# Performance work log

Hardware: AMD Instinct MI355X
Metric: run time of the kernel (lower is better)

Reference implementation:

```python
"""Hybrid conditioned decoder trunk: 2 layers, each = [adaLN-modulated RMSNorm -> parallel token mixers
(chunked causal gMLP spatial gating || sliding-window GQA with attention sinks and partial rotary),
per-channel sigmoid-gated merge, one output projection] + [adaLN-modulated RMSNorm -> gated MLP with
causal depthwise conv], plain residual adds with adaLN gates, final RMSNorm.

Inputs:  x (BATCH, SEQ, D_MODEL) float32, c (BATCH, D_MODEL) float32, positions (BATCH, SEQ) int32,
         per-layer parameters stacked on a leading DEPTH axis.
Output:  (BATCH, SEQ, D_MODEL).
"""
import jax, jax.numpy as jnp
from jax import lax

D_MODEL = 1024
BATCH = 4
SEQ = 4096
DEPTH = 2

N_Q_HEADS = 16
N_KV_HEADS = 2
HEAD_DIM = 64
Q_PER_KV = N_Q_HEADS // N_KV_HEADS
WINDOW = 128
ATTN_BLOCK = 128
ROPE_THETA = 500000.0
ROT_DIM = HEAD_DIM // 4
SGU_WIDTH = 1024
SGU_GROUPS = 8
SGU_GROUP_DIM = SGU_WIDTH // SGU_GROUPS
SGU_CHUNK = 128
FFN_DIM = 2816
CONV_WIDTH = 3
NORM_EPS = 1e-6

Q_END = N_Q_HEADS * HEAD_DIM
K_END = Q_END + N_KV_HEADS * HEAD_DIM
V_END = K_END + N_KV_HEADS * HEAD_DIM
Z_END = V_END + 2 * SGU_WIDTH
IN_COLS = Z_END + 2 * D_MODEL


def rms_norm(x, w):
    xf = x.astype(jnp.float32)
    y = xf * lax.rsqrt(jnp.mean(xf * xf, axis=-1, keepdims=True) + NORM_EPS)
    return (y * w.astype(jnp.float32)).astype(x.dtype)


def layer_norm(x, w, b):
    xf = x.astype(jnp.float32)
    mu = jnp.mean(xf, axis=-1, keepdims=True)
    var = jnp.mean(jnp.square(xf - mu), axis=-1, keepdims=True)
    y = (xf - mu) * lax.rsqrt(var + NORM_EPS)
    return (y * w.astype(jnp.float32) + b.astype(jnp.float32)).astype(x.dtype)


def rope_tables(positions, dtype):
    inv_freq = ROPE_THETA ** (-jnp.arange(0, ROT_DIM, 2, dtype=jnp.float32) / ROT_DIM)
    ang = positions.astype(jnp.float32)[..., None] * inv_freq
    return jnp.cos(ang)[:, :, None, :].astype(dtype), jnp.sin(ang)[:, :, None, :].astype(dtype)


def apply_partial_rope(x, cos, sin):
    half = ROT_DIM // 2
    x1, x2, xp = x[..., :half], x[..., half:ROT_DIM], x[..., ROT_DIM:]
    return jnp.concatenate([x1 * cos - x2 * sin, x2 * cos + x1 * sin, xp], axis=-1)


def sliding_window_attention(q, k, v, sinks):
    B, S = q.shape[0], q.shape[1]
    nb = S // ATTN_BLOCK
    qb = q.reshape(B, nb, ATTN_BLOCK, N_KV_HEADS, Q_PER_KV, HEAD_DIM)
    kb = k.reshape(B, nb, ATTN_BLOCK, N_KV_HEADS, HEAD_DIM)
    vb = v.reshape(B, nb, ATTN_BLOCK, N_KV_HEADS, HEAD_DIM)
    pad = ((0, 0), (1, 0), (0, 0), (0, 0), (0, 0))
    k_band = jnp.concatenate([jnp.pad(kb[:, :-1], pad), kb], axis=2)
    v_band = jnp.concatenate([jnp.pad(vb[:, :-1], pad), vb], axis=2)
    scores = jnp.einsum('bnqhgd,bnkhd->bnhgqk', qb, k_band).astype(jnp.float32) * (HEAD_DIM ** -0.5)
    i = jnp.arange(ATTN_BLOCK)[:, None]
    j = jnp.arange(2 * ATTN_BLOCK)[None, :]
    band = (j > i + ATTN_BLOCK - WINDOW) & (j <= i + ATTN_BLOCK)
    exists = (jnp.arange(nb)[:, None, None] > 0) | (j >= ATTN_BLOCK)[None]
    mask = (band[None] & exists)[None, :, None, None]
    scores = jnp.where(mask, scores, -jnp.inf)
    sink = sinks.astype(jnp.float32).reshape(N_KV_HEADS, Q_PER_KV)[None, None, :, :, None, None]
    m = jnp.maximum(jnp.max(scores, axis=-1, keepdims=True), sink)
    p = jnp.exp(scores - m)
    denom = jnp.sum(p, axis=-1, keepdims=True) + jnp.exp(sink - m)
    out = jnp.einsum('bnhgqk,bnkhd->bnqhgd', (p / denom).astype(v.dtype), v_band)
    return out.reshape(B, S, N_Q_HEADS * HEAD_DIM)


def spatial_gating(z, ln_w, ln_b, w_s, b_s):
    B, S = z.shape[0], z.shape[1]
    u, v = jnp.split(z, 2, axis=-1)
    v = layer_norm(v, ln_w, ln_b)
    vb = v.reshape(B, S // SGU_CHUNK, SGU_CHUNK, SGU_GROUPS, SGU_GROUP_DIM)
    causal = jnp.tril(jnp.ones((SGU_CHUNK, SGU_CHUNK), dtype=bool))
    w = jnp.where(causal[None], w_s, jnp.zeros_like(w_s))
    f = jnp.einsum('gts,bnsgc->bntgc', w, vb) + b_s.T[None, None, :, :, None]
    return u * f.reshape(B, S, SGU_WIDTH)


def conv_ffn(h, w_gate, w_up, conv_w, conv_b, w_down):
    a = h @ w_gate
    S = a.shape[1]
    a_pad = jnp.pad(a, ((0, 0), (CONV_WIDTH - 1, 0), (0, 0)))
    a = conv_b + sum(conv_w[k] * a_pad[:, k:k + S] for k in range(CONV_WIDTH))
    return (jax.nn.silu(a) * (h @ w_up)) @ w_down


def setup_inputs(seed: int = 0) -> dict:
    key = jax.random.key(seed)
    ks = jax.random.split(key, 24)
    L, D = DEPTH, D_MODEL
    nrm = lambda k, shape, s: jax.random.normal(k, shape, jnp.float32) * s
    offsets = jax.random.randint(ks[2], (BATCH, 1), 0, 2048, dtype=jnp.int32)
    return {
        "x": nrm(ks[0], (BATCH, SEQ, D), 1.0),
        "c": nrm(ks[1], (BATCH, D), 1.0),
        "positions": offsets + jnp.arange(SEQ, dtype=jnp.int32)[None, :],
        "ada_w": nrm(ks[3], (L, D, 6 * D), D ** -0.5),
        "ada_b": nrm(ks[4], (L, 6 * D), 0.02),
        "norm1_w": 1.0 + nrm(ks[5], (L, D), 0.05),
        "w_in": nrm(ks[6], (L, D, IN_COLS), D ** -0.5),
        "attn_sinks": nrm(ks[7], (L, N_Q_HEADS), 0.5),
        "sgu_ln_w": 1.0 + nrm(ks[8], (L, SGU_WIDTH), 0.05),
        "sgu_ln_b": nrm(ks[9], (L, SGU_WIDTH), 0.02),
        "sgu_w": nrm(ks[10], (L, SGU_GROUPS, SGU_CHUNK, SGU_CHUNK), SGU_CHUNK ** -0.5),
        "sgu_b": 1.0 + nrm(ks[11], (L, SGU_GROUPS, SGU_CHUNK), 0.05),
        "proj_a": nrm(ks[12], (L, SGU_WIDTH, D), SGU_WIDTH ** -0.5),
        "proj_b": nrm(ks[13], (L, N_Q_HEADS * HEAD_DIM, D), (N_Q_HEADS * HEAD_DIM) ** -0.5),
        "w_out": nrm(ks[14], (L, D, D), D ** -0.5),
        "norm2_w": 1.0 + nrm(ks[15], (L, D), 0.05),
        "ffn_w_gate": nrm(ks[16], (L, D, FFN_DIM), D ** -0.5),
        "ffn_w_up": nrm(ks[17], (L, D, FFN_DIM), D ** -0.5),
        "ffn_conv_w": nrm(ks[18], (L, CONV_WIDTH, FFN_DIM), CONV_WIDTH ** -0.5),
        "ffn_conv_b": nrm(ks[19], (L, FFN_DIM), 0.01),
        "ffn_w_down": nrm(ks[20], (L, FFN_DIM, D), FFN_DIM ** -0.5),
        "final_norm_w": 1.0 + nrm(ks[21], (D,), 0.05),
    }


def reference(x, c, positions, ada_w, ada_b, norm1_w, w_in, attn_sinks, sgu_ln_w, sgu_ln_b, sgu_w, sgu_b,
              proj_a, proj_b, w_out, norm2_w, ffn_w_gate, ffn_w_up, ffn_conv_w, ffn_conv_b, ffn_w_down,
              final_norm_w):
    B, S = x.shape[0], x.shape[1]
    cos, sin = rope_tables(positions, x.dtype)
    c_act = jax.nn.silu(c)
    for l in range(DEPTH):
        mod = (c_act @ ada_w[l] + ada_b[l])[:, None, :]
        sh1, sc1, g1, sh2, sc2, g2 = jnp.split(mod, 6, axis=-1)
        h = rms_norm(x, norm1_w[l]) * (1 + sc1) + sh1
        proj = h @ w_in[l]
        q, k, v, z, gates = jnp.split(proj, [Q_END, K_END, V_END, Z_END], axis=-1)
        q = apply_partial_rope(q.reshape(B, S, N_Q_HEADS, HEAD_DIM), cos, sin)
        k = apply_partial_rope(k.reshape(B, S, N_KV_HEADS, HEAD_DIM), cos, sin)
        v = v.reshape(B, S, N_KV_HEADS, HEAD_DIM)
        y_attn = sliding_window_attention(q, k, v, attn_sinks[l])
        y_sgu = spatial_gating(jax.nn.gelu(z, approximate=False), sgu_ln_w[l], sgu_ln_b[l], sgu_w[l], sgu_b[l])
        gate_a, gate_b = jnp.split(jax.nn.sigmoid(gates), 2, axis=-1)
        merged = gate_a * (y_sgu @ proj_a[l]) + gate_b * (y_attn @ proj_b[l])
        x = x + g1 * (merged @ w_out[l])
        h2 = rms_norm(x, norm2_w[l]) * (1 + sc2) + sh2
        x = x + g2 * conv_ffn(h2, ffn_w_gate[l], ffn_w_up[l], ffn_conv_w[l], ffn_conv_b[l], ffn_w_down[l])
    return rms_norm(x, final_norm_w)
```

## Files before the change

kernel.hip:

```cpp
#include <hip/hip_runtime.h>
#include <hip/hip_cooperative_groups.h>
#include <cstdio>
#include <cstdint>
#include <cmath>
#include <type_traits>
namespace cg = cooperative_groups;
namespace pg8 {
#define PG8_LAS __attribute__((address_space(3)))
typedef unsigned short bf16_t;
typedef short bf16x8 __attribute__((ext_vector_type(8)));
typedef float f32x4 __attribute__((ext_vector_type(4)));
typedef unsigned u32x4 __attribute__((ext_vector_type(4)));
constexpr int BM = 256, BK = 64, HALF = 128, HTB = HALF * BK * 2  , STAGE_BYTES = 8 * HTB, NXCD = 8, WGM = 8;

__host__ __device__ __forceinline__ int lds_byte(int r, int c) { const int st = (r >> 4) * 2 + (c >> 5), rr = r & 15, cc = c & 31, ob = rr * 64 + cc * 2; return st * 1024 + (ob ^ (((ob >> 9) & 1) << 5)); }
__host__ __device__ __forceinline__ void stage_rc(int b, int& R, int& C) { const int st = b / 1024, sb = b % 1024, swz = sb ^ (((sb >> 9) & 1) << 5); R = (st >> 1) * 16 + swz / 64; C = (st & 1) * 32 + (swz % 64) / 2; }
__host__ __device__ __forceinline__ int perm32(int rho) { const int n = rho >> 4, i = rho & 15; return 8 * (i >> 2) + 4 * n + (i & 3); }

struct Unit { int pm, pn; };
struct Gemm { const bf16_t* A; const bf16_t* Bt; int M, N, K; int a_div; size_t a_sel; };

struct StaticOrder {
    int nM, nN, nwg, G, c;
    __host__ __device__ void init(int M, int N, int G_, int c_) { nM = M / BM; nN = N / BM; nwg = nM * nN; G = G_; c = c_; }
// ... 131 lines not shown
            PG8_BAR; PG8_WAIT_L(0); PG8_MMA(1, 0, At, B0); PG8_BAR; PG8_SCHED;
            PG8_STAGE(PG8_SB(1, 1), b3 + hstep, voffB);
            PG8_WAIT_V(6); PG8_BAR; PG8_MMA(1, 1, At, B1); PG8_BAR;
            }
        }
        if constexpr (ALIGN_EPI) { if (wr == 0) PG8_BAR; }
        if constexpr (!Epi::AFTER_DRAIN) { E(acc, cur, wr, wc, fr, fq); S.done(cur); }
        if (!has_next) break;
#pragma unroll
        for (int a = 0; a < 2; ++a)
#pragma unroll
            for (int b = 0; b < 2; ++b)
#pragma unroll
                for (int m = 0; m < 4; ++m)
#pragma unroll
                    for (int n = 0; n < 2; ++n) acc[a][b][m][n] = (f32x4){0.f, 0.f, 0.f, 0.f};
        cur = nxt; cA = nA; cB = nB; ++ui;
        if constexpr (ALIGN_EPI) { if (wr == 1) PG8_BAR; }
    }
    PG8_WAIT_V(0);
    if constexpr (!ALIGN_EPI) { if (wr == 0) PG8_BAR; }
    PG8_BAR;
    if constexpr (Epi::AFTER_DRAIN) { E.fused(acc, cur, wr, wc, fr, fq, lds, wid, lane); S.done(cur); }
#undef PG8_SA
#undef PG8_SB
#undef PG8_STAGE
#undef PG8_LDA
#undef PG8_LDB
#undef PG8_MMA
#undef PG8_WAIT_V
#undef PG8_WAIT_L
#undef PG8_BAR
#undef PG8_SCHED
}
}
namespace pg8 {
__device__ __forceinline__ float bf_lo(unsigned w) { return __uint_as_float(w << 16); }
__device__ __forceinline__ float bf_hi(unsigned w) { return __uint_as_float(w & 0xffff0000u); }
__device__ __forceinline__ float sigm(float v) { return __builtin_amdgcn_rcpf(1.0f + __expf(-v)); }
__device__ __forceinline__ u32x4 pack8(f32x4 v0, f32x4 v1) { u32x4 w; w.x = cvt_pk_bf16(v0[0], v0[1]); w.y = cvt_pk_bf16(v0[2], v0[3]); w.z = cvt_pk_bf16(v1[0], v1[1]); w.w = cvt_pk_bf16(v1[2], v1[3]); return w; }

struct EpiInProj {
    static constexpr bool PERM = true, AFTER_DRAIN = false;
    bf16_t *Q, *Kb, *Vb, *U, *VS, *GA, *GB; const float* rope;
    __device__ __forceinline__ void operator()(const f32x4 (&acc)[2][2][4][2], const Unit& u, int wr, int wc, int fr, int fq) const {
        const int pn = u.pn, row0 = u.pm * BM + wr * 64 + fr, cl = wc * 32 + 8 * fq;
        int kind, ldc; bf16_t *b0, *b1;
        if (pn < 4)       { kind = 0; ldc = 1024; b0 = Q + pn * 256 + cl; b1 = b0 + 128; }
        else if (pn == 4) { kind = 1; ldc = 128;  b0 = Kb + cl; b1 = Vb + cl; }
        else if (pn < 9)  { kind = 2; ldc = 1024; b0 = U + (pn - 5) * 256 + cl; b1 = b0 + 128; }
        else if (pn < 13) { kind = 2; ldc = 1024; b0 = VS + (pn - 9) * 256 + cl; b1 = b0 + 128; }
        else if (pn < 17) { kind = 3; ldc = 1024; b0 = GA + (pn - 13) * 256 + cl; b1 = b0 + 128; }
        else              { kind = 3; ldc = 1024; b0 = GB + (pn - 17) * 256 + cl; b1 = b0 + 128; }
        const bool ropelane = ((wc & 1) == 0) && (fq < 2);
        const float sgn = (fq == 0) ? -1.f : 1.f;
#pragma unroll
        for (int ai = 0; ai < 2; ++ai)
#pragma unroll
            for (int m = 0; m < 4; ++m) {
                const int row = row0 + ai * HALF + m * 16;
                f32x4 c0 = {1.f, 1.f, 1.f, 1.f}, c1 = c0, s0 = {0.f, 0.f, 0.f, 0.f}, s1 = s0;
                if (kind <= 1 && ropelane) { const f32x4* rp = (const f32x4*)(rope + (size_t)row * 16); c0 = rp[0]; c1 = rp[1]; s0 = rp[2]; s1 = rp[3]; }
#pragma unroll
                for (int bj = 0; bj < 2; ++bj) {
                    f32x4 v0 = acc[ai][bj][m][0], v1 = acc[ai][bj][m][1];
                    if (kind == 0 || (kind == 1 && bj == 0)) {
                        f32x4 p0, p1;
#pragma unroll
                        for (int i = 0; i < 4; ++i) { p0[i] = __shfl_xor(v0[i], 16); p1[i] = __shfl_xor(v1[i], 16); }
                        v0 = v0 * c0 + (p0 * s0) * sgn; v1 = v1 * c1 + (p1 * s1) * sgn;
                        if (kind == 0) { v0 = v0 * 0.125f; v1 = v1 * 0.125f; }
                    } else if (kind == 2) {
                        f32x2 a = gelu_pk((f32x2){v0[0], v0[1]}), b = gelu_pk((f32x2){v0[2], v0[3]}), c = gelu_pk((f32x2){v1[0], v1[1]}), d = gelu_pk((f32x2){v1[2], v1[3]});
                        v0 = (f32x4){a.x, a.y, b.x, b.y}; v1 = (f32x4){c.x, c.y, d.x, d.y};
                    } else if (kind == 3) {
#pragma unroll
                        for (int i = 0; i < 4; ++i) { v0[i] = sigm(v0[i]); v1[i] = sigm(v1[i]); }
                    }
                    *(u32x4*)((bj ? b1 : b0) + (size_t)row * ldc) = pack8(v0, v1);
                }
            }
    }
};
struct EpiGateMul {
    static constexpr bool PERM = true, AFTER_DRAIN = false;
    bf16_t* T; const bf16_t *GA, *GB;
    __device__ __forceinline__ void operator()(const f32x4 (&acc)[2][2][4][2], const Unit& u, int wr, int wc, int fr, int fq) const {
        const int pn = u.pn, row0 = u.pm * BM + wr * 64 + fr, cl = wc * 32 + 8 * fq;
        const bf16_t* G = (pn < 4 ? GB : GA) + (pn & 3) * 256 + cl; bf16_t* O = T + pn * 256 + cl;
#pragma unroll
        for (int ai = 0; ai < 2; ++ai)
#pragma unroll
            for (int m = 0; m < 4; ++m) {
                const int row = row0 + ai * HALF + m * 16;
#pragma unroll
                for (int bj = 0; bj < 2; ++bj) {
                    const u32x4 g = *(const u32x4*)(G + (size_t)row * 1024 + bj * HALF);
                    const f32x4 g0 = {bf_lo(g.x), bf_hi(g.x), bf_lo(g.y), bf_hi(g.y)}, g1 = {bf_lo(g.z), bf_hi(g.z), bf_lo(g.w), bf_hi(g.w)};
                    *(u32x4*)(O + (size_t)row * 2048 + bj * HALF) = pack8(acc[ai][bj][m][0] * g0, acc[ai][bj][m][1] * g1);
                }
            }
    }
};
struct EpiResid {
    static constexpr bool PERM = false, AFTER_DRAIN = false;
    const float* xin; float* out; const float* g;
    __device__ __forceinline__ void operator()(const f32x4 (&acc)[2][2][4][2], const Unit& u, int wr, int wc, int fr, int fq) const {
        const int row0 = u.pm * BM + wr * 64 + fr, col0 = u.pn * BM + wc * 32 + 4 * fq, b = u.pm >> 4;
        f32x4 gv[2][2];
#pragma unroll
        for (int bj = 0; bj < 2; ++bj)
#pragma unroll
            for (int n = 0; n < 2; ++n) gv[bj][n] = *(const f32x4*)(g + (size_t)b * 6144 + col0 + bj * HALF + n * 16);
#pragma unroll
        for (int ai = 0; ai < 2; ++ai)
#pragma unroll
            for (int m = 0; m < 4; ++m) {
                const size_t off = (size_t)(row0 + ai * HALF + m * 16) * 1024 + col0;
#pragma unroll
                for (int bj = 0; bj < 2; ++bj)
#pragma unroll
                    for (int n = 0; n < 2; ++n) { const f32x4 x = *(const f32x4*)(xin + off + bj * HALF + n * 16); *(f32x4*)(out + off + bj * HALF + n * 16) = x + gv[bj][n] * acc[ai][bj][m][n]; }
            }
    }
};
__device__ __forceinline__ float dpp_ctl_shl15(float v) { return __int_as_float(__builtin_amdgcn_update_dpp(0, __float_as_int(v), 0x10F, 0xF, 0xF, false)); }
__device__ __forceinline__ float dpp_ctl_shl14(float v) { return __int_as_float(__builtin_amdgcn_update_dpp(0, __float_as_int(v), 0x10E, 0xF, 0xF, false)); }
__device__ __forceinline__ float dpp_ctl_shr1(float old, float v) { return __int_as_float(__builtin_amdgcn_update_dpp(__float_as_int(old), __float_as_int(v), 0x111, 0xF, 0xF, false)); }
__device__ __forceinline__ float dpp_ctl_shr2(float old, float v) { return __int_as_float(__builtin_amdgcn_update_dpp(__float_as_int(old), __float_as_int(v), 0x112, 0xF, 0xF, false)); }
struct EpiGUConv {
    static constexpr bool PERM = true, AFTER_DRAIN = false;
    bf16_t* ACT; float *RAWA, *RAWU, *TAILA; const float *cw, *cb; PG8_LAS unsigned char* xch;
    __device__ __forceinline__ void operator()(const f32x4 (&acc)[2][2][4][2], const Unit& u, int wr, int wc, int fr, int fq) const {
        const int cl = wc * 32 + 8 * fq, f0 = u.pn * 128 + cl;
        PG8_LAS float* X = (PG8_LAS float*)xch;
        if (fr >= 14) {
#pragma unroll
            for (int ai = 0; ai < 2; ++ai) { PG8_LAS float* p = X + ((ai * 2 + wr) * 2 + (fr - 14)) * 128 + cl; *(PG8_LAS f32x4*)p = acc[ai][0][3][0]; *(PG8_LAS f32x4*)(p + 4) = acc[ai][0][3][1]; }
            if (wr == 1) { float* t = TAILA + ((size_t)u.pm * 2 + (fr - 14)) * 2816 + f0; *(f32x4*)t = acc[1][0][3][0]; *(f32x4*)(t + 4) = acc[1][0][3][1]; }
        }
        if (wr == 0 && fr < 2) { const size_t o = ((size_t)u.pm * 2 + fr) * 2816 + f0;
            *(f32x4*)(RAWA + o) = acc[0][0][0][0]; *(f32x4*)(RAWA + o + 4) = acc[0][0][0][1]; *(f32x4*)(RAWU + o) = acc[0][1][0][0]; *(f32x4*)(RAWU + o + 4) = acc[0][1][0][1]; }
        asm volatile("s_waitcnt lgkmcnt(0)" ::: "memory"); __builtin_amdgcn_s_barrier(); asm volatile("" ::: "memory");
        f32x4 k0[2], k1[2], k2[2], kb[2];
#pragma unroll
        for (int n = 0; n < 2; ++n) { k0[n] = *(const f32x4*)(cw + f0 + 4 * n); k1[n] = *(const f32x4*)(cw + 2816 + f0 + 4 * n); k2[n] = *(const f32x4*)(cw + 2 * 2816 + f0 + 4 * n); kb[n] = *(const f32x4*)(cb + f0 + 4 * n); }
        const int row0 = u.pm * BM + wr * 64 + fr;
#pragma unroll
        for (int ai = 0; ai < 2; ++ai) {
            f32x4 P[2] = {{0.f, 0.f, 0.f, 0.f}, {0.f, 0.f, 0.f, 0.f}};
            if (!(ai == 0 && wr == 0) && fr >= 14) { const int pai = (wr == 1) ? ai : ai - 1, pwr = (wr == 1) ? 0 : 1;
                const PG8_LAS float* p = X + ((pai * 2 + pwr) * 2 + (fr - 14)) * 128 + cl; P[0] = *(const PG8_LAS f32x4*)p; P[1] = *(const PG8_LAS f32x4*)(p + 4); }
#pragma unroll
            for (int m = 0; m < 4; ++m) {
                f32x4 r[2];
#pragma unroll
                for (int n = 0; n < 2; ++n)
#pragma unroll
                    for (int i = 0; i < 4; ++i) {
                        const float cur = acc[ai][0][m][n][i], prev = (m == 0) ? P[n][i] : acc[ai][0][m == 0 ? 0 : m - 1][n][i];
                        const float p1 = dpp_ctl_shr1(dpp_ctl_shl15(prev), cur), p2 = dpp_ctl_shr2(dpp_ctl_shl14(prev), cur);
                        const float cv = kb[n][i] + k0[n][i] * p2 + k1[n][i] * p1 + k2[n][i] * cur;
                        r[n][i] = cv * sigm(cv) * acc[ai][1][m][n][i];
                    }
                *(u32x4*)(ACT + (size_t)(row0 + ai * HALF + m * 16) * 2816 + f0) = pack8(r[0], r[1]);
            }
        }
    }
};
}
#define LAS __attribute__((address_space(3)))
typedef unsigned short bf16;
typedef unsigned v4u __attribute__((ext_vector_type(4)));
typedef unsigned v2u __attribute__((ext_vector_type(2)));
typedef float f32x4 __attribute__((ext_vector_type(4)));
using pg8::bf_lo; using pg8::bf_hi; using pg8::cvt_pk_bf16;

constexpr int M = 16384, D = 1024, SEQ = 4096, INC = 5376, FF = 2816, NL = 2;
constexpr size_t MiB = 1u << 20;
constexpr size_t WS_MOD = 0, WS_ROPE = 1 * MiB, WS_RAWA = 2 * MiB, WS_RAWU = 3 * MiB + 512 * 1024, WS_TAILA = 5 * MiB;
constexpr size_t WS_W = 8 * MiB, WS_WIN = WS_W, WS_PAB = WS_W + 10 * MiB + 512 * 1024, WS_WO2 = WS_PAB + 4 * MiB, WS_WGU = WS_WO2 + 4 * MiB, WS_WD = WS_WGU + 11 * MiB;
constexpr size_t WS_H = 43 * MiB, WS_VS = 75 * MiB, WS_T = 43 * MiB, WS_Q = 107 * MiB, WS_K = 139 * MiB, WS_V = 143 * MiB, WS_U = 147 * MiB, WS_GA = 179 * MiB, WS_GB = 211 * MiB;
constexpr size_t WS_ACT = 107 * MiB, WS_END = 256 * MiB;
static_assert(WS_WD + (size_t)D * FF * 2 <= WS_H && WS_GB + 32 * MiB <= WS_END && WS_ACT + 88 * MiB <= WS_END && WS_TAILA + 3 * MiB / 2 <= WS_W, "ws map");
constexpr int LDS_BYTES = 147456;
#define LDS_WAIT() asm volatile("s_waitcnt lgkmcnt(0)" ::: "memory")

__device__ __forceinline__ unsigned f2bf(float f) { unsigned u = __builtin_bit_cast(unsigned, f); return (u + 0x7fffu + ((u >> 16) & 1u)) >> 16; }
__device__ __forceinline__ unsigned pk2(float lo, float hi) { return f2bf(lo) | (f2bf(hi) << 16); }
__device__ __forceinline__ float wave_sum(float v) {
#pragma unroll
    for (int o = 1; o < 64; o <<= 1) v += __shfl_xor(v, o);
    return v;
}
__device__ __forceinline__ void tr_item(const float* W, int N, bf16* WT, int dpitch, int koff, int drow0, int k0, int n0, LAS float* scr, int lane) {
#pragma unroll 8
    for (int i = 0; i < 32; ++i) { const int kk = 2 * i + (lane >> 5); scr[kk * 33 + (lane & 31)] = W[(size_t)(k0 + kk) * N + n0 + (lane & 31)]; }
    LDS_WAIT(); asm volatile("" ::: "memory");
    const int c = lane & 7;
#pragma unroll
    for (int j = 0; j < 4; ++j) { const int n = (lane >> 3) + 8 * j; const LAS float* s = scr + (8 * c) * 33 + n;
        v4u o; o.x = pk2(s[0 * 33], s[1 * 33]); o.y = pk2(s[2 * 33], s[3 * 33]); o.z = pk2(s[4 * 33], s[5 * 33]); o.w = pk2(s[6 * 33], s[7 * 33]);
        *(v4u*)(WT + (size_t)(drow0 + n) * dpitch + koff + k0 + 8 * c) = o; }
    LDS_WAIT(); asm volatile("" ::: "memory");
}

typedef short bf16x8_t __attribute__((ext_vector_type(8)));
constexpr int ATT_KP = 144, ATT_VP = 528, ATT_VOFF = 256 * ATT_KP;
constexpr int SGU_STAT = 0, SGU_VT = 1024, SGU_VP = 272, SGU_WREG = 64 * SGU_VP;
static_assert(ATT_VOFF + 64 * ATT_VP <= 131072 && SGU_VT + 8 * SGU_WREG <= LDS_BYTES, "mixer LDS maps");

__device__ __forceinline__ void attn_unit(LAS unsigned char* lds, bf16* Q, const bf16* Kg, const bf16* Vg, const float* snk, int unit, int tid) {
    const int lane = tid & 63, wave = tid >> 6, fr = lane & 15, fq = lane >> 4;
    const int b = unit >> 6, n = (unit >> 1) & 31, h = unit & 1, r0 = b * SEQ + n * 128, hq = 8 * h + wave;
    const v4u zero4 = {0u, 0u, 0u, 0u};
    bf16* qbase = Q + (size_t)(r0 + fr) * 1024 + hq * 64;
    bf16x8_t qf[8][2];
#pragma unroll
    for (int mt = 0; mt < 8; ++mt) { qf[mt][0] = *(const bf16x8_t*)(qbase + (size_t)mt * 16 * 1024 + 8 * fq); qf[mt][1] = *(const bf16x8_t*)(qbase + (size_t)mt * 16 * 1024 + 32 + 8 * fq); }
#pragma unroll
    for (int i = 0; i < 4; ++i) { const int idx = tid + 512 * i, j = idx >> 3, c = idx & 7, p = n * 128 - 128 + j;
        v4u w = zero4; if (p >= 0) w = *(const v4u*)(Kg + (size_t)(b * SEQ + p) * 128 + h * 64 + c * 8);
        *(LAS v4u*)(lds + j * ATT_KP + c * 16) = w; }
#pragma unroll
    for (int i = 0; i < 2; ++i) { const int idx = tid + 512 * i, j = (idx >> 3) * 2, c = idx & 7, p = n * 128 - 128 + j;
        v4u w0 = zero4, w1 = zero4;
        if (p >= 0) { w0 = *(const v4u*)(Vg + (size_t)(b * SEQ + p) * 128 + h * 64 + c * 8); w1 = *(const v4u*)(Vg + (size_t)(b * SEQ + p + 1) * 128 + h * 64 + c * 8); }
        const unsigned A0[4] = {w0.x, w0.y, w0.z, w0.w}, A1[4] = {w1.x, w1.y, w1.z, w1.w};
#pragma unroll
        for (int e = 0; e < 8; ++e) { const unsigned lo = (e & 1) ? (A0[e >> 1] >> 16) : (A0[e >> 1] & 0xffffu), hi = (e & 1) ? (A1[e >> 1] & 0xffff0000u) : (A1[e >> 1] << 16);
            *(LAS unsigned*)(lds + ATT_VOFF + (8 * c + e) * ATT_VP + j * 2) = lo | hi; } }
    __syncthreads();
    const float sink = snk[hq];
    bool lo_ok[4];
#pragma unroll
    for (int i = 0; i < 4; ++i) lo_ok[i] = (4 * fq + i - fr) > 0;
#pragma unroll
    for (int mt = 0; mt < 8; ++mt) {
        f32x4 st[9];
#pragma unroll
        for (int kb = 0; kb < 9; ++kb) { const LAS unsigned char* kp = lds + (16 * (mt + kb) + fr) * ATT_KP + 16 * fq;
            const bf16x8_t k0 = *(const LAS bf16x8_t*)kp, k1 = *(const LAS bf16x8_t*)(kp + 64);
            f32x4 z = {0.f, 0.f, 0.f, 0.f}; z = __builtin_amdgcn_mfma_f32_16x16x32_bf16(k0, qf[mt][0], z, 0, 0, 0); z = __builtin_amdgcn_mfma_f32_16x16x32_bf16(k1, qf[mt][1], z, 0, 0, 0); st[kb] = z; }
        float mx = sink;
#pragma unroll
        for (int kb = 0; kb < 9; ++kb) {
            const bool tile_ok = (n > 0) || (mt + kb >= 8);
#pragma unroll
            for (int i = 0; i < 4; ++i) { const bool ok = tile_ok && (kb == 0 ? lo_ok[i] : (kb == 8 ? !lo_ok[i] : true));
                st[kb][i] = ok ? st[kb][i] : -INFINITY; mx = fmaxf(mx, st[kb][i]); }
        }
        mx = fmaxf(mx, __shfl_xor(mx, 16)); mx = fmaxf(mx, __shfl_xor(mx, 32));
        float ls = 0.f;
#pragma unroll
        for (int kb = 0; kb < 9; ++kb)
#pragma unroll
            for (int i = 0; i < 4; ++i) { const float p = __expf(st[kb][i] - mx); st[kb][i] = p; ls += p; }
        ls += __shfl_xor(ls, 16); ls += __shfl_xor(ls, 32);
        const float inv = 1.f / (ls + __expf(sink - mx));
        f32x4 o[4];
#pragma unroll
        for (int dt = 0; dt < 4; ++dt) o[dt] = (f32x4){0.f, 0.f, 0.f, 0.f};
#pragma unroll
        for (int kp = 0; kp < 5; ++kp) {
            v4u pw; pw.x = cvt_pk_bf16(st[2 * kp][0], st[2 * kp][1]); pw.y = cvt_pk_bf16(st[2 * kp][2], st[2 * kp][3]);
            if (kp < 4) { pw.z = cvt_pk_bf16(st[(2 * kp + 1) % 9][0], st[(2 * kp + 1) % 9][1]); pw.w = cvt_pk_bf16(st[(2 * kp + 1) % 9][2], st[(2 * kp + 1) % 9][3]); } else { pw.z = 0u; pw.w = 0u; }
// ... 129 lines not shown
        if ((++sp & 255u) == 0u) { if (xb_ld(&bar[XB_TMO])) break; if (sp > XB_SPIN_CAP) { atomicAdd(&bar[XB_TMO], 1u); break; } }
    }
    nloc = mine > 0u ? mine : 1u; nx = cnt > 0u ? cnt : 1u;
}

__device__ __forceinline__ void xcd_barrier(const XcdBarrier& b) {
    asm volatile("s_waitcnt vmcnt(0)" ::: "memory");
    __syncthreads();
    if (threadIdx.x == 0) {
        unsigned* bar = b.bar;
        __builtin_amdgcn_s_waitcnt(0);
        unsigned nloc = b.st[0], nx = b.st[1];
        if (nloc == 0u) { xcd_barrier_complete(bar, b.x, nloc, nx); b.st[0] = nloc; b.st[1] = nx; }
        const unsigned old = xb_add(&bar[XB_XSUB(b.x)], 1u);
        const unsigned gen = old / nloc;
        if (old + 1u == (gen + 1u) * nloc) {
            __builtin_amdgcn_fence(__ATOMIC_RELEASE, "agent");
            asm volatile("s_waitcnt vmcnt(0)" ::: "memory");
            const unsigned og = xb_add(&bar[XB_TOP], 1u);
            const unsigned tg = og / nx;
            if (og + 1u == (tg + 1u) * nx) xb_add(&bar[XB_TOPGEN], 1u);
            else XB_SPIN(xb_ld(&bar[XB_TOPGEN]) == tg, bar);
            __builtin_amdgcn_fence(__ATOMIC_ACQUIRE, "agent");
            xb_add(&bar[XB_XGEN(b.x)], 1u);
            asm volatile("s_waitcnt vmcnt(0)" ::: "memory");
        } else {
            XB_SPIN(xb_ld(&bar[XB_XGEN(b.x)]) == gen, bar);
            __builtin_amdgcn_fence(__ATOMIC_ACQUIRE, "agent");
            asm volatile("s_waitcnt vmcnt(0)" ::: "memory");
        }
    }
    __syncthreads();
}

constexpr size_t WS_BAR = 7 * MiB;
constexpr int XST_OFF = LDS_BYTES - 256, XCH_OFF = 131072;
struct Args { const void* in[22]; float* out; unsigned char* ws; float invf[8]; };

__global__ void __launch_bounds__(512, 2) fwd_mega(Args a) {
    extern __shared__ __attribute__((aligned(16))) unsigned char lds_raw[];
    cg::grid_group grid = cg::this_grid();
    LAS unsigned char* lds = (LAS unsigned char*)lds_raw;
    const int tid = threadIdx.x, lane = tid & 63, wave = __builtin_amdgcn_readfirstlane(tid >> 6);
    const int G = gridDim.x, bx = blockIdx.x;
    const int gw = bx * 8 + wave, NGW = G * 8, gtid = bx * 512 + tid, NTH = G * 512;
#define WSP(off) ((bf16*)(a.ws + (off)))
#define INF(k) ((const float*)a.in[k])
    volatile LAS unsigned* xst = (volatile LAS unsigned*)(lds + XST_OFF);
    if (tid < 2) xst[tid] = 0u;
    unsigned* barw = (unsigned*)(a.ws + WS_BAR);
    if (bx == 0) for (int i = tid; i < XCD_BAR_WORDS; i += 512) __hip_atomic_store(barw + i, 0u, __ATOMIC_RELAXED, __HIP_MEMORY_SCOPE_AGENT);
    XcdBarrier bar; bar.bar = barw; bar.x = 0; bar.st = xst;
    {
        float* cs = (float*)lds_raw; float* red = cs + 4096;
        for (int u = bx; u < 192; u += G) {
            const int l = u / 96, cb = u % 96;
            for (int i = tid; i < 4096; i += 512) { const float v = INF(1)[i]; cs[i] = v / (1.f + __expf(-v)); }
            __syncthreads();
            const int kg = tid >> 6, col = tid & 63, j = cb * 64 + col;
            const float* w = INF(3) + (size_t)l * 1024 * 6144 + (size_t)(kg * 128) * 6144 + j;
            float a0 = 0.f, a1 = 0.f, a2 = 0.f, a3 = 0.f;
#pragma unroll 8
            for (int k = 0; k < 128; ++k) { const float wv = w[(size_t)k * 6144]; const int kk = kg * 128 + k; a0 += cs[kk] * wv; a1 += cs[1024 + kk] * wv; a2 += cs[2048 + kk] * wv; a3 += cs[3072 + kk] * wv; }
            red[(kg * 4 + 0) * 64 + col] = a0; red[(kg * 4 + 1) * 64 + col] = a1; red[(kg * 4 + 2) * 64 + col] = a2; red[(kg * 4 + 3) * 64 + col] = a3;
            __syncthreads();
            if (tid < 256) { const int b = tid >> 6, cc = tid & 63; float s = 0.f;
#pragma unroll
                for (int q = 0; q < 8; ++q) s += red[(q * 4 + b) * 64 + cc];
                ((float*)(a.ws + WS_MOD))[(size_t)(l * 4 + b) * 6144 + cb * 64 + cc] = s + INF(4)[l * 6144 + cb * 64 + cc]; }
            __syncthreads();
        }
        for (int row = gtid; row < M; row += NTH) {
            const float p = (float)((const int*)a.in[2])[row];
#pragma unroll
            for (int d = 0; d < 8; ++d) { const float ang = p * a.invf[d]; const double rev = (double)ang * 0.15915494309189535; const float f = (float)(rev - rint(rev));
                ((float*)(a.ws + WS_ROPE))[(size_t)row * 16 + d] = __builtin_amdgcn_cosf(f); ((float*)(a.ws + WS_ROPE))[(size_t)row * 16 + 8 + d] = __builtin_amdgcn_sinf(f); }
        }
    }

    auto layer_body = [&](auto Lc) __attribute__((always_inline)) {
        constexpr int l = decltype(Lc)::value;
        {
            LAS float* scr = (LAS float*)(lds + wave * 16384);
            for (int it0 = gw; it0 < 8960; it0 += NGW) {
                int it = it0;
                if (it < 2688) { const int kb = it / 168, nb = it % 168; tr_item(INF(6) + (size_t)l * D * INC, INC, WSP(WS_WIN), 1024, 0, 32 * nb, 64 * kb, 32 * nb, scr, lane); continue; } it -= 2688;
                if (it < 512) { const int kb = it / 32, nb = it % 32; tr_item(INF(13) + (size_t)l * D * D, D, WSP(WS_PAB), 1024, 0, 32 * nb, 64 * kb, 32 * nb, scr, lane); continue; } it -= 512;
                if (it < 512) { const int kb = it / 32, nb = it % 32; tr_item(INF(12) + (size_t)l * D * D, D, WSP(WS_PAB), 1024, 0, 1024 + 32 * nb, 64 * kb, 32 * nb, scr, lane); continue; } it -= 512;
                if (it < 1024) { const int cp = it / 512, r = it % 512, kb = r / 32, nb = r % 32; tr_item(INF(14) + (size_t)l * D * D, D, WSP(WS_WO2), 2048, cp * 1024, 32 * nb, 64 * kb, 32 * nb, scr, lane); continue; } it -= 1024;
                if (it < 1408) { const int kb = it / 88, nb = it % 88, n0 = 32 * nb; tr_item(INF(16) + (size_t)l * D * FF, FF, WSP(WS_WGU), 1024, 0, (n0 >> 7) * 256 + (n0 & 127), 64 * kb, n0, scr, lane); continue; } it -= 1408;
                if (it < 1408) { const int kb = it / 88, nb = it % 88, n0 = 32 * nb; tr_item(INF(17) + (size_t)l * D * FF, FF, WSP(WS_WGU), 1024, 0, (n0 >> 7) * 256 + 128 + (n0 & 127), 64 * kb, n0, scr, lane); continue; } it -= 1408;
                { const int kb = it / 32, nb = it % 32; tr_item(INF(20) + (size_t)l * FF * D, D, WSP(WS_WD), 2816, 0, 32 * nb, 64 * kb, 32 * nb, scr, lane); }
            }
        }
        if (l == 0) { grid.sync(); bar = xcd_barrier_post(barw, xst); }
        {
            const float* xin = (l == 0) ? INF(0) : a.out; const float* nw = INF(5) + l * D; const float* ml = (const float*)(a.ws + WS_MOD) + (size_t)l * 4 * 6144;
            for (int m = gw; m < M; m += NGW) {
                const int b = m >> 12; const f32x4* xr = (const f32x4*)(xin + (size_t)m * D) + lane;
                f32x4 v[4]; float ss = 0.f;
#pragma unroll
                for (int j = 0; j < 4; ++j) { v[j] = xr[64 * j]; ss += (v[j].x * v[j].x + v[j].y * v[j].y) + (v[j].z * v[j].z + v[j].w * v[j].w); }
                const float rstd = rsqrtf(wave_sum(ss) * (1.f / D) + 1e-6f);
                v2u* o8 = (v2u*)(WSP(WS_H) + (size_t)m * D) + lane;
#pragma unroll
                for (int j = 0; j < 4; ++j) { const int col = 4 * lane + 256 * j; const f32x4 wv = *(const f32x4*)(nw + col), sh = *(const f32x4*)(ml + (size_t)b * 6144 + col), sc = *(const f32x4*)(ml + (size_t)b * 6144 + 1024 + col);
                    const f32x4 y = (v[j] * rstd) * wv * (sc + 1.0f) + sh; v2u w; w.x = cvt_pk_bf16(y.x, y.y); w.y = cvt_pk_bf16(y.z, y.w); o8[64 * j] = w; }
            }
        }
        xcd_barrier(bar);
        {
            pg8::Gemm g{WSP(WS_H), WSP(WS_WIN), M, INC, D, 1 << 20, 0}; pg8::StaticOrder S; S.init(M, INC, G, bx);
            pg8::EpiInProj E{WSP(WS_Q), WSP(WS_K), WSP(WS_V), WSP(WS_U), WSP(WS_VS), WSP(WS_GA), WSP(WS_GB), (const float*)(a.ws + WS_ROPE)};
            pg8::gemm_phase<pg8::EpiInProj, pg8::StaticOrder, true, true>(lds, g, S, E);
        }
        xcd_barrier(bar);
        {
            int tid_ = threadIdx.x; asm volatile("" : "+v"(tid_));
            for (int it = bx; it < 512; it += G) {
                if (it < 256) attn_unit(lds, WSP(WS_Q), WSP(WS_K), WSP(WS_V), INF(7) + l * 16, it, tid_);
                else sgu_unit(lds, WSP(WS_U), WSP(WS_VS), INF(8) + l * 1024, INF(9) + l * 1024, INF(10) + (size_t)l * 8 * 128 * 128, INF(11) + l * 8 * 128, it - 256, tid_);
            }
        }
        xcd_barrier(bar);
        {
            pg8::Gemm g{WSP(WS_Q), WSP(WS_PAB), M, 2048, D, 4, (size_t)(WS_U - WS_Q)}; pg8::StaticOrder S; S.init(M, 2048, G, bx);
            pg8::EpiGateMul E{WSP(WS_T), WSP(WS_GA), WSP(WS_GB)};
            pg8::gemm_phase<pg8::EpiGateMul, pg8::StaticOrder, true, true>(lds, g, S, E);
        }
        xcd_barrier(bar);
        {
            pg8::Gemm g{WSP(WS_T), WSP(WS_WO2), M, D, 2048, 1 << 20, 0}; pg8::StaticOrder S; S.init(M, D, G, bx);
            pg8::EpiResid E{(l == 0) ? INF(0) : a.out, a.out, (const float*)(a.ws + WS_MOD) + (size_t)l * 4 * 6144 + 2048};
            pg8::gemm_phase<pg8::EpiResid, pg8::StaticOrder, true, true>(lds, g, S, E);
        }
        xcd_barrier(bar);
        {
            const float* nw = INF(15) + l * D; const float* ml = (const float*)(a.ws + WS_MOD) + (size_t)l * 4 * 6144;
            for (int m = gw; m < M; m += NGW) {
                const int b = m >> 12; const f32x4* xr = (const f32x4*)(a.out + (size_t)m * D) + lane;
                f32x4 v[4]; float ss = 0.f;
#pragma unroll
                for (int j = 0; j < 4; ++j) { v[j] = xr[64 * j]; ss += (v[j].x * v[j].x + v[j].y * v[j].y) + (v[j].z * v[j].z + v[j].w * v[j].w); }
                const float rstd = rsqrtf(wave_sum(ss) * (1.f / D) + 1e-6f);
                v2u* o8 = (v2u*)(WSP(WS_H) + (size_t)m * D) + lane;
#pragma unroll
                for (int j = 0; j < 4; ++j) { const int col = 4 * lane + 256 * j; const f32x4 wv = *(const f32x4*)(nw + col), sh = *(const f32x4*)(ml + (size_t)b * 6144 + 3072 + col), sc = *(const f32x4*)(ml + (size_t)b * 6144 + 4096 + col);
                    const f32x4 y = (v[j] * rstd) * wv * (sc + 1.0f) + sh; v2u w; w.x = cvt_pk_bf16(y.x, y.y); w.y = cvt_pk_bf16(y.z, y.w); o8[64 * j] = w; }
            }
        }
        xcd_barrier(bar);
        {
            pg8::Gemm g{WSP(WS_H), WSP(WS_WGU), M, 2 * FF, D, 1 << 20, 0}; pg8::StaticOrder S; S.init(M, 2 * FF, G, bx);
            pg8::EpiGUConv E{WSP(WS_ACT), (float*)(a.ws + WS_RAWA), (float*)(a.ws + WS_RAWU), (float*)(a.ws + WS_TAILA), INF(18) + (size_t)l * 3 * FF, INF(19) + (size_t)l * FF, lds + XCH_OFF};
            pg8::gemm_phase<pg8::EpiGUConv, pg8::StaticOrder, true, true>(lds, g, S, E);
        }
        xcd_barrier(bar);
        {
            pg8::Gemm g{WSP(WS_ACT), WSP(WS_WD), M, D, FF, 1 << 20, 0}; pg8::StaticOrder S; S.init(M, D, G, bx);
            {
                const float* cw = INF(18) + (size_t)l * 3 * FF; const float* cbp = INF(19) + (size_t)l * FF;
                const float* RA = (const float*)(a.ws + WS_RAWA); const float* RU = (const float*)(a.ws + WS_RAWU); const float* TA = (const float*)(a.ws + WS_TAILA);
                pg8::Unit fu;
                for (int i = 0; S.next(i, fu); ++i) {
                    if ((fu.pm & 15) == 0) continue;
                    for (int idx = threadIdx.x; idx < 2 * FF; idx += 512) {
                        const int j = idx / FF, f = idx % FF; const size_t cur = (size_t)fu.pm * 2 * FF, prv = (size_t)(fu.pm - 1) * 2 * FF;
                        const float a2 = RA[cur + j * FF + f], a1 = (j == 0) ? TA[prv + FF + f] : RA[cur + f], a0 = (j == 0) ? TA[prv + f] : TA[prv + FF + f];
                        const float cv = cbp[f] + cw[f] * a0 + cw[FF + f] * a1 + cw[2 * FF + f] * a2;
                        WSP(WS_ACT)[(size_t)(fu.pm * 256 + j) * FF + f] = (bf16)f2bf(cv * pg8::sigm(cv) * RU[cur + j * FF + f]);
                    }
                }
                asm volatile("s_waitcnt vmcnt(0)" ::: "memory"); __syncthreads();
            }
            pg8::EpiResid E{a.out, a.out, (const float*)(a.ws + WS_MOD) + (size_t)l * 4 * 6144 + 5120};
            pg8::gemm_phase<pg8::EpiResid, pg8::StaticOrder, true, true>(lds, g, S, E);
        }
        xcd_barrier(bar);
        };
    layer_body(std::integral_constant<int, 0>{});
    layer_body(std::integral_constant<int, 1>{});
    for (int m = gw; m < M; m += NGW) {
        f32x4* xr = (f32x4*)(a.out + (size_t)m * D) + lane;
        f32x4 v[4]; float ss = 0.f;
#pragma unroll
        for (int j = 0; j < 4; ++j) { v[j] = xr[64 * j]; ss += (v[j].x * v[j].x + v[j].y * v[j].y) + (v[j].z * v[j].z + v[j].w * v[j].w); }
        const float rstd = rsqrtf(wave_sum(ss) * (1.f / D) + 1e-6f);
#pragma unroll
        for (int j = 0; j < 4; ++j) { const f32x4 wv = *(const f32x4*)(INF(21) + 4 * lane + 256 * j); xr[64 * j] = (v[j] * rstd) * wv; }
    }
}

extern "C" void kernel_launch(void* const* d_in, const int* in_sizes, int n_in, void* d_out, int out_size, void* d_ws, size_t ws_size, hipStream_t stream) {
    static int grid = 0;
    if (grid == 0) {
        if (n_in != 22 || out_size != M * D || ws_size < WS_END) { fprintf(stderr, "kernel_launch: unexpected shapes (n_in %d, out %d, ws %zu)\n", n_in, out_size, ws_size); grid = -1; return; }
        int dev = 0, cus = 0, per_cu = 0;
        hipGetDevice(&dev); hipDeviceGetAttribute(&cus, hipDeviceAttributeMultiprocessorCount, dev);
        if (hipFuncSetAttribute((const void*)fwd_mega, hipFuncAttributeMaxDynamicSharedMemorySize, LDS_BYTES) != hipSuccess) { fprintf(stderr, "kernel_launch: hipFuncSetAttribute failed\n"); grid = -1; return; }
        if (hipOccupancyMaxActiveBlocksPerMultiprocessor(&per_cu, (const void*)fwd_mega, 512, LDS_BYTES) != hipSuccess || per_cu < 1) { fprintf(stderr, "kernel_launch: occupancy query gives %d\n", per_cu); per_cu = 1; }
        (void)hipGetLastError();
        grid = cus * (per_cu > 1 ? 1 : per_cu);
    }
    if (grid < 0) return;
    Args a{};
    for (int i = 0; i < 22; ++i) a.in[i] = d_in[i];
    a.out = (float*)d_out; a.ws = (unsigned char*)d_ws;
    for (int d = 0; d < 8; ++d) a.invf[d] = (float)std::pow(500000.0, -(2.0 * d) / 16.0);
    void* args[] = {&a};
    hipError_t e = hipLaunchCooperativeKernel((const void*)fwd_mega, dim3(grid), dim3(512), args, LDS_BYTES, stream);
    if (e != hipSuccess) fprintf(stderr, "cooperative launch failed: %s (grid %d)\n", hipGetErrorString(e), grid);
}
```

Baseline: 1.629 ms.

## Sum gated attention and SGU projections in epilogue to halve output GEMM depth

The merge GEMM now pairs each attention-projection tile with its SGU-projection tile through a new PairOrder schedule. The first tile of a pair writes its gated partial to a scratch buffer, and the second adds that partial back in and writes the summed merged activation. The output projection then runs with K=1024 on the merged tensor instead of K=2048 on the concatenated tensor with duplicated w_out, and the w_out transpose prep shrinks accordingly. This removes half the output-GEMM FLOPs and one tensor-sized read. In exchange it adds an extra bf16 round-trip of the partial and relies on paired tiles being processed in order.

Result: no change. 1.597 ms (-1.9%).

```diff
diff --git a/kernel.hip b/kernel.hip
--- a/kernel.hip
+++ b/kernel.hip
@@ -237,22 +237,33 @@
             }
     }
 };
-struct EpiGateMul {
+struct PairOrder {
+    StaticOrder base;
+    __host__ __device__ void init(int M, int G_, int c_) { base.init(M, 1024, G_, c_); }
+    __host__ __device__ bool next(int i, Unit& u) const { Unit b; if (!base.next(i >> 1, b)) return false; u.pm = b.pm; u.pn = b.pn + 4 * (i & 1); return true; }
+    __device__ __forceinline__ void a_ready(const Unit&) const {}
+    __device__ __forceinline__ void done(const Unit&) const {}
+};
+struct EpiMerge {
     static constexpr bool PERM = true, AFTER_DRAIN = false;
-    bf16_t* T; const bf16_t *GA, *GB;
+    bf16_t *P1, *MG; const bf16_t *GA, *GB;
     __device__ __forceinline__ void operator()(const f32x4 (&acc)[2][2][4][2], const Unit& u, int wr, int wc, int fr, int fq) const {
-        const int pn = u.pn, row0 = u.pm * BM + wr * 64 + fr, cl = wc * 32 + 8 * fq;
-        const bf16_t* G = (pn < 4 ? GB : GA) + (pn & 3) * 256 + cl; bf16_t* O = T + pn * 256 + cl;
+        const int pn = u.pn, row0 = u.pm * BM + wr * 64 + fr, co = (pn & 3) * 256 + wc * 32 + 8 * fq;
+        const bf16_t* G = (pn < 4 ? GB : GA) + co;
 #pragma unroll
         for (int ai = 0; ai < 2; ++ai)
 #pragma unroll
             for (int m = 0; m < 4; ++m) {
-                const int row = row0 + ai * HALF + m * 16;
+                const size_t ro = (size_t)(row0 + ai * HALF + m * 16) * 1024 + co;
 #pragma unroll
                 for (int bj = 0; bj < 2; ++bj) {
-                    const u32x4 g = *(const u32x4*)(G + (size_t)row * 1024 + bj * HALF);
+                    const u32x4 g = *(const u32x4*)(G + ro - co + bj * HALF);
                     const f32x4 g0 = {bf_lo(g.x), bf_hi(g.x), bf_lo(g.y), bf_hi(g.y)}, g1 = {bf_lo(g.z), bf_hi(g.z), bf_lo(g.w), bf_hi(g.w)};
-                    *(u32x4*)(O + (size_t)row * 2048 + bj * HALF) = pack8(acc[ai][bj][m][0] * g0, acc[ai][bj][m][1] * g1);
+                    f32x4 v0 = acc[ai][bj][m][0] * g0, v1 = acc[ai][bj][m][1] * g1;
+                    if (pn < 4) { *(u32x4*)(P1 + ro + bj * HALF) = pack8(v0, v1); }
+                    else { const u32x4 p = *(const u32x4*)(P1 + ro + bj * HALF);
+                        v0 = v0 + (f32x4){bf_lo(p.x), bf_hi(p.x), bf_lo(p.y), bf_hi(p.y)}; v1 = v1 + (f32x4){bf_lo(p.z), bf_hi(p.z), bf_lo(p.w), bf_hi(p.w)};
+                        *(u32x4*)(MG + ro + bj * HALF) = pack8(v0, v1); }
                 }
             }
     }
@@ -336,7 +347,7 @@
 constexpr size_t WS_MOD = 0, WS_ROPE = 1 * MiB, WS_RAWA = 2 * MiB, WS_RAWU = 3 * MiB + 512 * 1024, WS_TAILA = 5 * MiB;
 constexpr size_t WS_W = 8 * MiB, WS_WIN = WS_W, WS_PAB = WS_W + 10 * MiB + 512 * 1024, WS_WO2 = WS_PAB + 4 * MiB, WS_WGU = WS_WO2 + 4 * MiB, WS_WD = WS_WGU + 11 * MiB;
 constexpr size_t WS_H = 43 * MiB, WS_VS = 75 * MiB, WS_T = 43 * MiB, WS_Q = 107 * MiB, WS_K = 139 * MiB, WS_V = 143 * MiB, WS_U = 147 * MiB, WS_GA = 179 * MiB, WS_GB = 211 * MiB;
-constexpr size_t WS_ACT = 107 * MiB, WS_END = 256 * MiB;
+constexpr size_t WS_MG = 43 * MiB, WS_P1 = 75 * MiB, WS_ACT = 107 * MiB, WS_END = 256 * MiB;
 static_assert(WS_WD + (size_t)D * FF * 2 <= WS_H && WS_GB + 32 * MiB <= WS_END && WS_ACT + 88 * MiB <= WS_END && WS_TAILA + 3 * MiB / 2 <= WS_W, "ws map");
 constexpr int LDS_BYTES = 147456;
 #define LDS_WAIT() asm volatile("s_waitcnt lgkmcnt(0)" ::: "memory")
@@ -632,12 +643,12 @@
         constexpr int l = decltype(Lc)::value;
         {
             LAS float* scr = (LAS float*)(lds + wave * 16384);
-            for (int it0 = gw; it0 < 8960; it0 += NGW) {
+            for (int it0 = gw; it0 < 8448; it0 += NGW) {
                 int it = it0;
                 if (it < 2688) { const int kb = it / 168, nb = it % 168; tr_item(INF(6) + (size_t)l * D * INC, INC, WSP(WS_WIN), 1024, 0, 32 * nb, 64 * kb, 32 * nb, scr, lane); continue; } it -= 2688;
                 if (it < 512) { const int kb = it / 32, nb = it % 32; tr_item(INF(13) + (size_t)l * D * D, D, WSP(WS_PAB), 1024, 0, 32 * nb, 64 * kb, 32 * nb, scr, lane); continue; } it -= 512;
                 if (it < 512) { const int kb = it / 32, nb = it % 32; tr_item(INF(12) + (size_t)l * D * D, D, WSP(WS_PAB), 1024, 0, 1024 + 32 * nb, 64 * kb, 32 * nb, scr, lane); continue; } it -= 512;
-                if (it < 1024) { const int cp = it / 512, r = it % 512, kb = r / 32, nb = r % 32; tr_item(INF(14) + (size_t)l * D * D, D, WSP(WS_WO2), 2048, cp * 1024, 32 * nb, 64 * kb, 32 * nb, scr, lane); continue; } it -= 1024;
+                if (it < 512) { const int kb = it / 32, nb = it % 32; tr_item(INF(14) + (size_t)l * D * D, D, WSP(WS_WO2), 1024, 0, 32 * nb, 64 * kb, 32 * nb, scr, lane); continue; } it -= 512;
                 if (it < 1408) { const int kb = it / 88, nb = it % 88, n0 = 32 * nb; tr_item(INF(16) + (size_t)l * D * FF, FF, WSP(WS_WGU), 1024, 0, (n0 >> 7) * 256 + (n0 & 127), 64 * kb, n0, scr, lane); continue; } it -= 1408;
                 if (it < 1408) { const int kb = it / 88, nb = it % 88, n0 = 32 * nb; tr_item(INF(17) + (size_t)l * D * FF, FF, WSP(WS_WGU), 1024, 0, (n0 >> 7) * 256 + 128 + (n0 & 127), 64 * kb, n0, scr, lane); continue; } it -= 1408;
                 { const int kb = it / 32, nb = it % 32; tr_item(INF(20) + (size_t)l * FF * D, D, WSP(WS_WD), 2816, 0, 32 * nb, 64 * kb, 32 * nb, scr, lane); }
@@ -674,13 +685,13 @@
         }
         xcd_barrier(bar);
         {
-            pg8::Gemm g{WSP(WS_Q), WSP(WS_PAB), M, 2048, D, 4, (size_t)(WS_U - WS_Q)}; pg8::StaticOrder S; S.init(M, 2048, G, bx);
-            pg8::EpiGateMul E{WSP(WS_T), WSP(WS_GA), WSP(WS_GB)};
-            pg8::gemm_phase<pg8::EpiGateMul, pg8::StaticOrder, true, true>(lds, g, S, E);
+            pg8::Gemm g{WSP(WS_Q), WSP(WS_PAB), M, 2048, D, 4, (size_t)(WS_U - WS_Q)}; pg8::PairOrder S; S.init(M, G, bx);
+            pg8::EpiMerge E{WSP(WS_P1), WSP(WS_MG), WSP(WS_GA), WSP(WS_GB)};
+            pg8::gemm_phase<pg8::EpiMerge, pg8::PairOrder, true, true>(lds, g, S, E);
         }
         xcd_barrier(bar);
         {
-            pg8::Gemm g{WSP(WS_T), WSP(WS_WO2), M, D, 2048, 1 << 20, 0}; pg8::StaticOrder S; S.init(M, D, G, bx);
+            pg8::Gemm g{WSP(WS_MG), WSP(WS_WO2), M, D, D, 1 << 20, 0}; pg8::StaticOrder S; S.init(M, D, G, bx);
             pg8::EpiResid E{(l == 0) ? INF(0) : a.out, a.out, (const float*)(a.ws + WS_MOD) + (size_t)l * 4 * 6144 + 2048};
             pg8::gemm_phase<pg8::EpiResid, pg8::StaticOrder, true, true>(lds, g, S, E);
         }
```
